# Performance work log

Measured on AMD Instinct MI355X. Metric: run time of the kernel, lower is better.

The kernel has to match this reference:

```python
import jax, jax.numpy as jnp
from jax import lax
import numpy as np

D_MODEL = 2048
BATCH = 1
SEQ = 8192
DEPTH = 1
DEC_BATCH = 128
DEC_SEQ = 1
PAST_LEN = 2048
PAGE_SIZE = 128

N_META = 16
ATTN_WIDTH = D_MODEL // 2
POOL_WIDTH = D_MODEL - ATTN_WIDTH
HEAD_DIM = 128
N_HEADS = ATTN_WIDTH // HEAD_DIM
N_KV_HEADS = 2
N_IDX_HEADS = 16
IDX_DIM = 64
TOPK_MAX = 256
POOL_WINDOWS = (2, 4, 8, 16)
N_POOL_GROUPS = len(POOL_WINDOWS)
POOL_GROUP_WIDTH = POOL_WIDTH // N_POOL_GROUPS
POOL_HIST = max(POOL_WINDOWS) - 1
D_FF = 4 * D_MODEL
ROPE_THETA = 10000.0
EPS = 1e-6
Q_BLOCK = 128
NEG = -1e30
SPLIT_SIZES = (N_HEADS * HEAD_DIM, N_KV_HEADS * HEAD_DIM, N_KV_HEADS * HEAD_DIM,
               N_IDX_HEADS * IDX_DIM, IDX_DIM, N_IDX_HEADS, POOL_WIDTH)
IN_WIDTH = sum(SPLIT_SIZES)


def rmsnorm(x, g):
    xf = x.astype(jnp.float32)
    y = xf * lax.rsqrt(jnp.mean(xf * xf, axis=-1, keepdims=True) + EPS)
    return (y * g.astype(jnp.float32)).astype(x.dtype)


def rope(x, pos):
    d = x.shape[-1]
    inv = ROPE_THETA ** (-jnp.arange(0, d, 2, dtype=jnp.float32) / d)
    ang = pos.astype(jnp.float32)[:, None] * inv[None, :]
    cos = jnp.cos(ang)[:, None, :]
    sin = jnp.sin(ang)[:, None, :]
    xf = x.astype(jnp.float32)
    x1, x2 = xf[..., : d // 2], xf[..., d // 2:]
    return jnp.concatenate([x1 * cos - x2 * sin, x1 * sin + x2 * cos], axis=-1).astype(x.dtype)


def mixer_inputs(x, pos, g_mix, w_in):
    b, t, _ = x.shape
    z = rmsnorm(x, g_mix) @ w_in
    idx = [int(v) for v in np.cumsum(SPLIT_SIZES)[:-1]]
    q, k, v, qi, ki, wi, u = jnp.split(z, idx, axis=-1)
    q = rope(q.reshape(b, t, N_HEADS, HEAD_DIM), pos)
    k = rope(k.reshape(b, t, N_KV_HEADS, HEAD_DIM), pos)
    v = v.reshape(b, t, N_KV_HEADS, HEAD_DIM)
    qi = rope(qi.reshape(b, t, N_IDX_HEADS, IDX_DIM), pos)
    ki = rope(ki[:, :, None, :], pos)[:, :, 0, :]
    wi = wi * (N_IDX_HEADS ** -0.5)
    return q, k, v, qi, ki, wi, u


def indexer_scores(q_idx, w_idx, k_idx, q_pos, k_pos):
    dots = jnp.einsum('bthd,bsd->bths', q_idx.astype(jnp.float32), k_idx.astype(jnp.float32))
    s = jnp.einsum('bths,bth->bts', jax.nn.relu(dots) * (IDX_DIM ** -0.5), w_idx.astype(jnp.float32))
    causal = k_pos[None, :] <= q_pos[:, None]
    return jnp.where(causal[None], s, NEG)


def sparse_attend(q, k_sel, v_sel, valid):
    b, t = q.shape[:2]
    qg = q.reshape(b, t, N_KV_HEADS, N_HEADS // N_KV_HEADS, HEAD_DIM).astype(jnp.float32)
    sc = jnp.einsum('btngd,btsnd->btngs', qg, k_sel.astype(jnp.float32)) * (HEAD_DIM ** -0.5)
    sc = jnp.where(valid[:, :, None, None, :], sc, NEG)
    p = jax.nn.softmax(sc, axis=-1)
    o = jnp.einsum('btngs,btsnd->btngd', p, v_sel.astype(jnp.float32))
    return o.reshape(b, t, ATTN_WIDTH).astype(q.dtype)


def gather_rows(a, idx):
    return jax.vmap(lambda ab, ib: ab[ib])(a, idx)


def prompt_attention(q, k, v, q_idx, w_idx, k_idx):
    b, t_len = q.shape[:2]
    n_blk = -(-t_len // Q_BLOCK)
    t_pad = n_blk * Q_BLOCK
    pad = t_pad - t_len
    padt = lambda a: jnp.pad(a, [(0, 0), (0, pad)] + [(0, 0)] * (a.ndim - 2))
    q, k, v, q_idx, w_idx, k_idx = (padt(a) for a in (q, k, v, q_idx, w_idx, k_idx))
    pos_pad = jnp.arange(t_pad, dtype=jnp.int32)
    top_k = min(TOPK_MAX, t_len // 4)

    def to_blocks(a):
        return jnp.moveaxis(a.reshape((b, n_blk, Q_BLOCK) + a.shape[2:]), 1, 0)

    def block(args):
        qb, qib, wb, pb = args
        sc = indexer_scores(qib, wb, k_idx, pb, pos_pad)
        sel = lax.top_k(sc, top_k)[1]
        valid = sel <= pb[None, :, None]
        return sparse_attend(qb, gather_rows(k, sel), gather_rows(v, sel), valid)

    out = lax.map(block, (to_blocks(q), to_blocks(q_idx), to_blocks(w_idx), pos_pad.reshape(n_blk, Q_BLOCK)))
    return jnp.moveaxis(out, 0, 1).reshape(b, t_pad, ATTN_WIDTH)[:, :t_len]


def sample_attention(q, k_new, v_new, q_idx, w_idx, kidx_new, pos, cache_k, cache_v, cache_kidx, page_table):
    db, s_len = q.shape[:2]
    past = page_table.shape[1] * PAGE_SIZE
    L = past + s_len
    kidx_past = cache_kidx[page_table].reshape(db, past, IDX_DIM)
    kidx_all = jnp.concatenate([kidx_past, kidx_new.astype(kidx_past.dtype)], axis=1)
    sc = indexer_scores(q_idx, w_idx, kidx_all, pos, jnp.arange(L, dtype=jnp.int32))
    sel = lax.top_k(sc, min(TOPK_MAX, L // 4))[1]
    valid = sel <= pos[None, :, None]
    in_past = sel < past
    sel_p = jnp.minimum(sel, past - 1)
    phys = jnp.take_along_axis(page_table, (sel_p // PAGE_SIZE).reshape(db, -1), axis=1).reshape(sel.shape)
    off = sel_p % PAGE_SIZE
    sel_n = jnp.clip(sel - past, 0, s_len - 1)

    def pick(cache, new):
        from_past = cache[phys, off]
        from_new = gather_rows(new, sel_n).astype(from_past.dtype)
        return jnp.where(in_past[..., None, None], from_past, from_new)

    return sparse_attend(q, pick(cache_k, k_new), pick(cache_v, v_new), valid)


def pool_mixer(u_ext, pos, w_pool, pool_scale):
    b = u_ext.shape[0]
    t = pos.shape[0]
    uf = u_ext.astype(jnp.float32)
    cs = jnp.concatenate([jnp.zeros((b, 1, POOL_WIDTH), jnp.float32), jnp.cumsum(uf, axis=1)], axis=1)
    end = cs[:, POOL_HIST + 1:]
    cur = uf[:, POOL_HIST:]
    outs = []
    for g, w in enumerate(POOL_WINDOWS):
        sl = slice(g * POOL_GROUP_WIDTH, (g + 1) * POOL_GROUP_WIDTH)
        start = cs[:, POOL_HIST + 1 - w: POOL_HIST + 1 - w + t, sl]
        cnt = jnp.minimum(w, pos + 1).astype(jnp.float32)[None, :, None]
        outs.append((end[..., sl] - start) / cnt - cur[..., sl])
    d = jnp.stack(outs, axis=2)
    y = jnp.einsum('btgc,gcd->btgd', d, w_pool.astype(jnp.float32)).reshape(b, t, POOL_WIDTH)
    return (y * pool_scale.astype(jnp.float32)).astype(u_ext.dtype)


def squared_relu_mlp(h, g_mlp, w_up, w_down):
    a = jax.nn.relu(rmsnorm(h, g_mlp) @ w_up)
    return (a * a) @ w_down


def setup_inputs(seed: int = 0) -> dict:
    key = jax.random.key(seed)
    ks = jax.random.split(key, 17)
    n_pages = PAST_LEN // PAGE_SIZE
    n_used = DEC_BATCH * n_pages
    n_phys = n_used + max(1, n_used // 4)
    nrm = lambda k, shape, scale=1.0: jax.random.normal(k, shape, jnp.float32) * scale
    perm = jax.random.permutation(ks[0], n_phys)
    page_table = perm[:n_used].reshape(DEC_BATCH, n_pages).astype(jnp.int32)
    return {
        "x_prompt": nrm(ks[1], (BATCH, SEQ, D_MODEL)),
        "x_sample": nrm(ks[2], (DEC_BATCH, DEC_SEQ, D_MODEL)),
        "cache_k": nrm(ks[3], (DEPTH, n_phys, PAGE_SIZE, N_KV_HEADS, HEAD_DIM)),
        "cache_v": nrm(ks[4], (DEPTH, n_phys, PAGE_SIZE, N_KV_HEADS, HEAD_DIM)),
        "cache_kidx": nrm(ks[5], (DEPTH, n_phys, PAGE_SIZE, IDX_DIM)),
        "state_pool": nrm(ks[6], (DEPTH, DEC_BATCH, POOL_HIST, POOL_WIDTH)),
        "page_table": page_table,
        "meta_tokens": nrm(ks[7], (N_META, D_MODEL)),
        "g_mix": 1.0 + nrm(ks[8], (DEPTH, D_MODEL), 0.02),
        "w_in": nrm(ks[9], (DEPTH, D_MODEL, IN_WIDTH), D_MODEL ** -0.5),
        "w_pool": nrm(ks[10], (DEPTH, N_POOL_GROUPS, POOL_GROUP_WIDTH, POOL_GROUP_WIDTH), POOL_GROUP_WIDTH ** -0.5),
        "pool_scale": 1.0 + nrm(ks[11], (DEPTH, POOL_WIDTH), 0.1),
        "w_out": nrm(ks[12], (DEPTH, D_MODEL, D_MODEL), D_MODEL ** -0.5),
        "g_mlp": 1.0 + nrm(ks[13], (DEPTH, D_MODEL), 0.02),
        "w_up": nrm(ks[14], (DEPTH, D_MODEL, D_FF), D_MODEL ** -0.5),
        "w_down": nrm(ks[15], (DEPTH, D_FF, D_MODEL), D_FF ** -0.5),
        "g_final": 1.0 + nrm(ks[16], (D_MODEL,), 0.02),
    }


def reference(x_prompt, x_sample, cache_k, cache_v, cache_kidx, state_pool, page_table,
              meta_tokens, g_mix, w_in, w_pool, pool_scale, w_out, g_mlp, w_up, w_down, g_final):
    b = x_prompt.shape[0]
    meta = jnp.broadcast_to(meta_tokens[None].astype(x_prompt.dtype), (b, N_META, D_MODEL))
    hp = jnp.concatenate([meta, x_prompt], axis=1)
    pos_p = jnp.arange(hp.shape[1], dtype=jnp.int32)
    hs = x_sample
    past = page_table.shape[1] * PAGE_SIZE
    pos_s = past + jnp.arange(hs.shape[1], dtype=jnp.int32)
    kp_l, vp_l, kip_l, pp_l, ks_l, vs_l, kis_l, ps_l = [], [], [], [], [], [], [], []
    for l in range(DEPTH):
        q, k, v, qi, ki, wi, u = mixer_inputs(hp, pos_p, g_mix[l], w_in[l])
        att = prompt_attention(q, k, v, qi, wi, ki)
        u_ext = jnp.concatenate([jnp.zeros((b, POOL_HIST, POOL_WIDTH), u.dtype), u], axis=1)
        pool = pool_mixer(u_ext, pos_p, w_pool[l], pool_scale[l])
        hp = hp + jnp.concatenate([att, pool], axis=-1) @ w_out[l]
        hp = hp + squared_relu_mlp(hp, g_mlp[l], w_up[l], w_down[l])
        kp_l.append(k); vp_l.append(v); kip_l.append(ki); pp_l.append(u_ext[:, -POOL_HIST:])
        q, k, v, qi, ki, wi, u = mixer_inputs(hs, pos_s, g_mix[l], w_in[l])
        att = sample_attention(q, k, v, qi, wi, ki, pos_s, cache_k[l], cache_v[l], cache_kidx[l], page_table)
        u_ext = jnp.concatenate([state_pool[l].astype(u.dtype), u], axis=1)
        pool = pool_mixer(u_ext, pos_s, w_pool[l], pool_scale[l])
        hs = hs + jnp.concatenate([att, pool], axis=-1) @ w_out[l]
        hs = hs + squared_relu_mlp(hs, g_mlp[l], w_up[l], w_down[l])
        ks_l.append(k); vs_l.append(v); kis_l.append(ki); ps_l.append(u_ext[:, -POOL_HIST:])
    y_prompt = rmsnorm(hp, g_final)[:, N_META:]
    y_sample = rmsnorm(hs, g_final)
    return (y_prompt, y_sample,
            jnp.stack(kp_l), jnp.stack(vp_l), jnp.stack(kip_l), jnp.stack(pp_l),
            jnp.stack(ks_l), jnp.stack(vs_l), jnp.stack(kis_l), jnp.stack(ps_l))
```

## Files before the change

kernel.hip:

```cpp
#include <hip/hip_runtime.h>
#include <hip/hip_cooperative_groups.h>
#include <cstdio>
#include <cstdint>
namespace cg = cooperative_groups;

namespace pg8 {
#define PG8_LAS __attribute__((address_space(3)))
typedef unsigned short bf16_t;
typedef short bf16x8 __attribute__((ext_vector_type(8)));
typedef float f32x4 __attribute__((ext_vector_type(4)));
typedef unsigned u32x4 __attribute__((ext_vector_type(4)));
constexpr int BM = 256, BK = 64, HALF = 128, HTB = HALF * BK * 2  , STAGE_BYTES = 8 * HTB, NXCD = 8, WGM = 8;

__host__ __device__ __forceinline__ int lds_byte(int r, int c) { const int st = (r >> 4) * 2 + (c >> 5), rr = r & 15, cc = c & 31, ob = rr * 64 + cc * 2; return st * 1024 + (ob ^ (((ob >> 9) & 1) << 5)); }
__host__ __device__ __forceinline__ void stage_rc(int b, int& R, int& C) { const int st = b / 1024, sb = b % 1024, swz = sb ^ (((sb >> 9) & 1) << 5); R = (st >> 1) * 16 + swz / 64; C = (st & 1) * 32 + (swz % 64) / 2; }
__host__ __device__ __forceinline__ int perm32(int rho) { const int n = rho >> 4, i = rho & 15; return 8 * (i >> 2) + 4 * n + (i & 3); }

struct Unit { int pm, pn; };
struct Gemm { const bf16_t* A; const bf16_t* Bt; int M, N, K, lda, ldb, acs; };

struct StaticOrder {
    int nM, nN, nwg, G, c, rep;
    __host__ __device__ void init(int M, int N, int G_, int c_, int rep_ = 1) { nM = M / BM; nN = N / BM; nwg = nM * nN; G = G_; c = c_; rep = rep_; }
    __host__ __device__ bool next(int i, Unit& u) const {
// ... 382 lines not shown
                        v4u a_; a_.x = pk2(v0.x, v0.y); a_.y = pk2(v0.z, v0.w); a_.z = pk2(v1.x, v1.y); a_.w = pk2(v1.z, v1.w);
                        *(v4u*)((::bf16*)(ws + WS_VB) + (size_t)r * 256 + c) = a_; }
                } else if (pn < 10) {
                    const int hd = 4 * (pn - 6) + (c0 >> 5), j0 = c0 & 31;
                    f32x4 o1[2], o2[2];
#pragma unroll
                    for (int n = 0; n < 2; ++n) { const f32x4 co = *(const f32x4*)(cs + 128 + j0 + 4 * n), si = *(const f32x4*)(cs + 160 + j0 + 4 * n), x1 = acc[ai][0][m][n], x2 = acc[ai][1][m][n];
                        o1[n] = x1 * co - x2 * si; o2[n] = x1 * si + x2 * co; }
                    f16* qi = (f16*)(ws + WS_QI) + (size_t)r * 1024 + hd * 64 + j0;
                    *(f16x8v*)qi = (f16x8v){(f16)o1[0].x, (f16)o1[0].y, (f16)o1[0].z, (f16)o1[0].w, (f16)o1[1].x, (f16)o1[1].y, (f16)o1[1].z, (f16)o1[1].w};
                    *(f16x8v*)(qi + 32) = (f16x8v){(f16)o2[0].x, (f16)o2[0].y, (f16)o2[0].z, (f16)o2[0].w, (f16)o2[1].x, (f16)o2[1].y, (f16)o2[1].z, (f16)o2[1].w};
                    if (smp) { float* q32 = (float*)(ws + WS_QI32) + (size_t)b * 1024 + hd * 64 + j0; *(f32x4*)q32 = o1[0]; *(f32x4*)(q32 + 4) = o1[1]; *(f32x4*)(q32 + 32) = o2[0]; *(f32x4*)(q32 + 36) = o2[1]; }
                } else if (pn == 10) {
                    if (wc == 0) { const int j0 = c0;
                        f32x4 o1[2], o2[2];
#pragma unroll
                        for (int n = 0; n < 2; ++n) { const f32x4 co = *(const f32x4*)(cs + 128 + j0 + 4 * n), si = *(const f32x4*)(cs + 160 + j0 + 4 * n), x1 = acc[ai][0][m][n], x2 = acc[ai][1][m][n];
                            o1[n] = x1 * co - x2 * si; o2[n] = x1 * si + x2 * co; }
                        float* kio = (smp ? out + O_KIS + (size_t)b * 64 : out + O_KIP + (size_t)r * 64) + j0; *(f32x4*)kio = o1[0]; *(f32x4*)(kio + 4) = o1[1]; *(f32x4*)(kio + 32) = o2[0]; *(f32x4*)(kio + 36) = o2[1];
                        f16* ki = (f16*)(ws + WS_KI) + (size_t)r * 64 + j0;
                        *(f16x8v*)ki = (f16x8v){(f16)o1[0].x, (f16)o1[0].y, (f16)o1[0].z, (f16)o1[0].w, (f16)o1[1].x, (f16)o1[1].y, (f16)o1[1].z, (f16)o1[1].w};
                        *(f16x8v*)(ki + 32) = (f16x8v){(f16)o2[0].x, (f16)o2[0].y, (f16)o2[0].z, (f16)o2[0].w, (f16)o2[1].x, (f16)o2[1].y, (f16)o2[1].z, (f16)o2[1].w};
                    } else if (wc == 1 && fq < 2) { float* wo = (float*)(ws + WS_WI) + (size_t)r * 16 + 8 * fq; *(f32x4*)wo = acc[ai][0][m][0] * 0.25f; *(f32x4*)(wo + 4) = acc[ai][0][m][1] * 0.25f; }
                } else {
#pragma unroll
                    for (int bj = 0; bj < 2; ++bj) { const int c = (pn - 11) * 256 + 128 * bj + c0; const f32x4 v0 = acc[ai][bj][m][0], v1 = acc[ai][bj][m][1];
                        float* uo = (float*)(ws + WS_U) + (size_t)r * 1024 + c; *(f32x4*)uo = v0; *(f32x4*)(uo + 4) = v1;
                        if (!smp && r >= TP - 15) { float* po = out + O_PP + (size_t)(r - (TP - 15)) * 1024 + c; *(f32x4*)po = v0; *(f32x4*)(po + 4) = v1; }
                        if (smp) { float* po = out + O_PS + ((size_t)b * 15 + 14) * 1024 + c; *(f32x4*)po = v0; *(f32x4*)(po + 4) = v1; } }
                }
            }
    }
};
}

template <int PMODE = 0> __device__ __forceinline__ void p3_indexer_prompt(const Args& a, LAS unsigned char* lds, int bid, int G, int tid, int wave, int lane, bool dostore = true) {
    unsigned char* ws = a.ws;
    const f16* QI = (const f16*)(ws + WS_QI); const f16* KI = (const f16*)(ws + WS_KI); const float* WI = (const float*)(ws + WS_WI); float* SC = (float*)(ws + WS_SC);
    const int r = lane & 31, hh = lane >> 5;
    constexpr int WOFF = 18 * 4096;
    constexpr int CB = 20, T = 129 * 129 + 257 * CB;
    const int lo = (int)((long)bid * T / G), hi = (int)((long)(bid + 1) * T / G);
    int q = 0, P = 0;
    while (P + CB + (q >> 1) + 1 <= lo) { P += CB + (q >> 1) + 1; ++q; }
    for (; q <= 256 && P < hi; P += CB + (q >> 1) + 1, ++q) {
        const int t0 = q * 32; const int nkb = (q >> 1) + 1;
        const int kb_lo = lo - (P + CB) > 0 ? lo - (P + CB) : 0; const int kb_end = hi - (P + CB) < nkb ? hi - (P + CB) : nkb;
        if (kb_lo >= kb_end) continue;
        {
            __syncthreads();
            int tidv = tid; asm volatile("" : "+v"(tidv));
#pragma unroll
            for (int i = 0; i < 8; ++i) { const int rr = tidv & 31, c = 2 * (8 * i + (tidv >> 6)) + ((tidv >> 5) & 1);
                const v4u v = *(const v4u*)(QI + (size_t)(t0 + rr) * 1024 + c * 8);
                *(LAS v4u*)(lds + (c * 32 + rr) * 16) = v; }
            { const float wx = WI[(size_t)(t0 + (tidv & 31)) * 16 + (tidv >> 5)]; *(LAS float*)(lds + WOFF + ((tidv >> 5) * 32 + (tidv & 31)) * 4) = wx * 0.0625f; }
            __syncthreads();
            {
                const int rr = tidv & 31, dg = tidv >> 5; const int ks = dg >> 2, h2 = (dg >> 1) & 1, e0 = (dg & 1) * 4;
                float qa[4] = {0.f, 0.f, 0.f, 0.f};
#pragma unroll 4
                for (int h = 0; h < 16; ++h) { const float wh = *(const LAS float*)(lds + WOFF + (h * 32 + rr) * 4);
                    typedef _Float16 f16x4 __attribute__((ext_vector_type(4)));
                    const f16x4 qv = *(const LAS f16x4*)(lds + ((((h * 4 + ks) * 2 + h2) * 32) + rr) * 16 + e0 * 2);
                    qa[0] = fmaf(wh, (float)qv[0], qa[0]); qa[1] = fmaf(wh, (float)qv[1], qa[1]); qa[2] = fmaf(wh, (float)qv[2], qa[2]); qa[3] = fmaf(wh, (float)qv[3], qa[3]); }
                typedef _Float16 f16x4 __attribute__((ext_vector_type(4)));
// ... 258 lines not shown

template <int CTRL> __device__ __forceinline__ float dpp_f(float v) { return __builtin_bit_cast(float, __builtin_amdgcn_update_dpp(0, __builtin_bit_cast(int, v), CTRL, 0xf, 0xf, false)); }
__device__ __forceinline__ float row16_sum(float v) {
    v += dpp_f<0xB1>(v);
    v += dpp_f<0x4E>(v);
    v += dpp_f<0x124>(v);
    v += dpp_f<0x128>(v);
    return v;
}
typedef short s16x4 __attribute__((ext_vector_type(4)));
__device__ __forceinline__ s16x4 vtr(LAS unsigned char* p) { return __builtin_bit_cast(s16x4, __builtin_amdgcn_ds_read_tr16_b64_v4i16((LAS s16x4*)p)); }
constexpr int VROW = 288;
constexpr int ATT_WAVE_LDS = 1024 + 4096 + 32 * VROW;
struct AttnPre { int sel[4]; bf16x8_t qf[4]; };
__device__ __forceinline__ void attn_prefetch(const Args& a, AttnPre& P, int t, int kvh, int lane) {
    unsigned char* ws = a.ws; const int* SEL = (const int*)(ws + WS_SEL); const bf16* QB = (const bf16*)(ws + WS_QB);
    const bool smp = t >= TP; const int b = t - TP; const int cnt = smp ? TOPK : (t + 1 < TOPK ? t + 1 : TOPK);
    const int l16 = lane & 15, c = lane >> 4;
#pragma unroll
    for (int j = 0; j < 4; ++j) { const int kidx = 64 * j + lane; int sv = SEL[(size_t)t * TOPK + kidx];
        if (smp) sv = sv < PAST ? ((const int*)a.in[6])[b * NPAGES + (sv >> 7)] * PAGE + (sv & 127) : -1;
        P.sel[j] = kidx < cnt ? sv : 0; }
#pragma unroll
    for (int ks = 0; ks < 4; ++ks) { P.qf[ks] = (bf16x8_t){0, 0, 0, 0, 0, 0, 0, 0}; if (l16 < 4) P.qf[ks] = *(const bf16x8_t*)(QB + (size_t)t * 1024 + (kvh * 4 + l16) * 128 + 32 * ks + 8 * c); }
}
template <bool SMP, int APROBE = 0> __device__ __forceinline__ void attn_unit_mfma(const Args& a, LAS unsigned char* wl, int t, int kvh, int lane, const AttnPre& P) {
    unsigned char* ws = a.ws;
    const bf16* KB = (const bf16*)(ws + WS_KB); const bf16* VB = (const bf16*)(ws + WS_VB); bf16* CAT = (bf16*)(ws + (APROBE ? WS_Z : WS_CAT));
    LAS int* lsel = (LAS int*)wl; LAS float* lsc = (LAS float*)(wl + 1024); LAS unsigned char* vst = wl + 5120;
    const int cnt = SMP ? TOPK : (t + 1 < TOPK ? t + 1 : TOPK);
    const int l16 = lane & 15, c = lane >> 4;
    const int b = t - TP;
#pragma unroll
    for (int j = 0; j < 4; ++j) lsel[64 * j + lane] = P.sel[j];
    const float* ck = a.in[2] + kvh * 128; const float* cv = a.in[3] + kvh * 128;
    const float* nk = a.out + O_KS + (size_t)b * 256 + kvh * 128; const float* nv = a.out + O_VS + (size_t)b * 256 + kvh * 128;
    const char* ckb = (const char*)ck; const char* cvb = (const char*)cv;
    const long long dnk = (long long)((uintptr_t)nk - (uintptr_t)ck), dnv = (long long)((uintptr_t)nv - (uintptr_t)cv);
    bf16x8_t qf[4];
#pragma unroll
    for (int ks = 0; ks < 4; ++ks) qf[ks] = P.qf[ks];
    LDS_WAIT();
    const bf16* kbase = KB + kvh * 128 + 8 * c;
#define ATT_LOADK(kf, gp) do { _Pragma("unroll") for (int bb = 0; bb < 4; ++bb) { const int s_ = lsel[16 * (4 * (gp) + bb) + l16]; \
        if (!SMP) { const bf16* kr_ = kbase + (size_t)s_ * 256; _Pragma("unroll") for (int ks = 0; ks < 4; ++ks) kf[bb][ks] = *(const bf16x8_t*)(kr_ + 32 * ks); } \
        else { const float* kr_ = (const float*)(ckb + (s_ >= 0 ? (long long)s_ * 1024 : dnk)) + 8 * c; \
            _Pragma("unroll") for (int ks = 0; ks < 4; ++ks) { const f32x4 x_ = *(const f32x4*)(kr_ + 32 * ks), y_ = *(const f32x4*)(kr_ + 32 * ks + 4); \
                v4u pk_; pk_.x = pk2(x_.x, x_.y); pk_.y = pk2(x_.z, x_.w); pk_.z = pk2(y_.x, y_.y); pk_.w = pk2(y_.z, y_.w); kf[bb][ks] = __builtin_bit_cast(bf16x8_t, pk_); } } } } while (0)
#define ATT_QK(kf, gp) do { _Pragma("unroll") for (int bb = 0; bb < 4; ++bb) { f32x4 acc_ = {0.f, 0.f, 0.f, 0.f}; \
        _Pragma("unroll") for (int ks = 0; ks < 4; ++ks) acc_ = __builtin_amdgcn_mfma_f32_16x16x32_bf16(kf[bb][ks], qf[ks], acc_, 0, 0, 0); \
        const int k0_ = 16 * (4 * (gp) + bb) + 4 * c; \
        acc_.x = k0_ < cnt ? acc_.x : -INFINITY; acc_.y = k0_ + 1 < cnt ? acc_.y : -INFINITY; acc_.z = k0_ + 2 < cnt ? acc_.z : -INFINITY; acc_.w = k0_ + 3 < cnt ? acc_.w : -INFINITY; \
        if (l16 < 4) *(LAS f32x4*)(lsc + l16 * 256 + k0_) = acc_; } } while (0)
    const bf16* vbase = VB + kvh * 128 + 8 * l16;
#define ATT_LOADV(vr, st_) do { _Pragma("unroll") for (int i = 0; i < 8; ++i) { const int s_ = lsel[32 * (st_) + c + 4 * i]; \
        if (!SMP) vr[i] = *(const bf16x8_t*)(vbase + (size_t)s_ * 256); \
        else { const float* vp_ = (const float*)(cvb + (s_ >= 0 ? (long long)s_ * 1024 : dnv)) + 8 * l16; const f32x4 x_ = *(const f32x4*)vp_, y_ = *(const f32x4*)(vp_ + 4); \
            v4u pk_; pk_.x = pk2(x_.x, x_.y); pk_.y = pk2(x_.z, x_.w); pk_.z = pk2(y_.x, y_.y); pk_.w = pk2(y_.z, y_.w); vr[i] = __builtin_bit_cast(bf16x8_t, pk_); } } } while (0)
    bf16x8_t vr0[8], vr1[8];
    if constexpr (!SMP && APROBE == 3) { ATT_LOADV(vr0, 0); ATT_LOADV(vr1, 1); }
    else if constexpr (!SMP) {
      const bf16* kbase2 = KB + kvh * 128 + 8 * l16;
#define ATT_LOADKR(kr, st_) do { _Pragma("unroll") for (int i = 0; i < 8; ++i) { const int s_ = lsel[32 * (st_) + c + 4 * i]; kr[i] = *(const bf16x8_t*)(kbase2 + (size_t)s_ * 256); } } while (0)
#define ATT_QKS(kr, st_, DOLOAD) do { \
        _Pragma("unroll") for (int i = 0; i < 8; ++i) *(LAS bf16x8_t*)(vst + (c + 4 * i) * VROW + 16 * l16) = kr[i]; \
        if (DOLOAD) ATT_LOADKR(kr, (st_) + 2); \
        LDS_WAIT(); \
        _Pragma("unroll") for (int kb2 = 0; kb2 < 2; ++kb2) { f32x4 acc_ = {0.f, 0.f, 0.f, 0.f}; \
            _Pragma("unroll") for (int ks = 0; ks < 4; ++ks) { const bf16x8_t af_ = *(const LAS bf16x8_t*)(vst + (16 * kb2 + l16) * VROW + 64 * ks + 16 * c); \
                acc_ = __builtin_amdgcn_mfma_f32_16x16x32_bf16(af_, qf[ks], acc_, 0, 0, 0); } \
            const int k0_ = 32 * (st_) + 16 * kb2 + 4 * c; \
            acc_.x = k0_ < cnt ? acc_.x : -INFINITY; acc_.y = k0_ + 1 < cnt ? acc_.y : -INFINITY; acc_.z = k0_ + 2 < cnt ? acc_.z : -INFINITY; acc_.w = k0_ + 3 < cnt ? acc_.w : -INFINITY; \
            if (l16 < 4) *(LAS f32x4*)(lsc + l16 * 256 + k0_) = acc_; } \
        LDS_WAIT(); } while (0)
      bf16x8_t kr0[8], kr1[8];
      ATT_LOADKR(kr0, 0); ATT_LOADKR(kr1, 1);
#pragma unroll 1
      for (int st = 0; st < 8; st += 2) {
          if (st == 6) { ATT_LOADV(vr0, 0); ATT_LOADV(vr1, 1); }
          ATT_QKS(kr0, st, st + 2 < 8);
          ATT_QKS(kr1, st + 1, st + 3 < 8); }
#undef ATT_LOADKR
#undef ATT_QKS
    }
    else {
#pragma unroll 1
      for (int gp = 0; gp < 4; ++gp) { bf16x8_t kfA[4][4]; ATT_LOADK(kfA, gp); ATT_QK(kfA, gp); }
      ATT_LOADV(vr0, 0); ATT_LOADV(vr1, 1); }
#undef ATT_LOADK
#undef ATT_QK
    LDS_WAIT();
    float lsum[4];
    { const int g = lane >> 4, i16 = lane & 15; LAS f32x4* ps = (LAS f32x4*)(lsc + g * 256 + 16 * i16);
      f32x4 pv[4]; float m = -INFINITY;
#pragma unroll
      for (int j = 0; j < 4; ++j) { pv[j] = ps[j]; m = fmaxf(m, fmaxf(fmaxf(pv[j].x, pv[j].y), fmaxf(pv[j].z, pv[j].w))); }
// ... 11 lines not shown
    for (int db = 0; db < 8; ++db) oacc[db] = (f32x4){0.f, 0.f, 0.f, 0.f};
    LAS unsigned char* trp = vst + (4 * c + (l16 >> 2)) * VROW + 8 * (l16 & 3);
#define ATT_PV(vr, st, vnext, DOLOAD) do { \
        _Pragma("unroll") for (int i = 0; i < 8; ++i) *(LAS bf16x8_t*)(vst + (c + 4 * i) * VROW + 16 * l16) = vr[i]; \
        if (DOLOAD) ATT_LOADV(vnext, (st) + 2); \
        bf16x8_t pf = (bf16x8_t){0, 0, 0, 0, 0, 0, 0, 0}; \
        if (l16 < 4) { const f32x4 p0 = *(const LAS f32x4*)(lsc + l16 * 256 + 32 * (st) + 4 * c), p1 = *(const LAS f32x4*)(lsc + l16 * 256 + 32 * (st) + 16 + 4 * c); \
            v4u pk; pk.x = pk2(p0.x, p0.y); pk.y = pk2(p0.z, p0.w); pk.z = pk2(p1.x, p1.y); pk.w = pk2(p1.z, p1.w); pf = __builtin_bit_cast(bf16x8_t, pk); } \
        LDS_WAIT(); \
        _Pragma("unroll") for (int db = 0; db < 8; ++db) { const s16x4 lo = vtr(trp + 32 * db), hi = vtr(trp + 16 * VROW + 32 * db); \
            const bf16x8_t vf = (bf16x8_t){lo[0], lo[1], lo[2], lo[3], hi[0], hi[1], hi[2], hi[3]}; \
            oacc[db] = __builtin_amdgcn_mfma_f32_16x16x32_bf16(pf, vf, oacc[db], 0, 0, 0); } \
        LDS_WAIT(); } while (0)
#pragma unroll 1
    for (int st = 0; st < (APROBE == 4 ? 2 : 8); st += 2) {
        ATT_PV(vr0, st, vr0, st + 2 < 8);
        ATT_PV(vr1, st + 1, vr1, st + 3 < 8);
    }
#undef ATT_PV
#undef ATT_LOADV
    LAS unsigned short* obuf = (LAS unsigned short*)lsc;
    if (c == 0) {
        const float i0 = 1.f / lsum[0], i1 = 1.f / lsum[1], i2 = 1.f / lsum[2], i3 = 1.f / lsum[3];
#pragma unroll
        for (int db = 0; db < 8; ++db) { obuf[0 * 128 + 16 * db + l16] = (unsigned short)f2bf(oacc[db].x * i0); obuf[1 * 128 + 16 * db + l16] = (unsigned short)f2bf(oacc[db].y * i1);
            obuf[2 * 128 + 16 * db + l16] = (unsigned short)f2bf(oacc[db].z * i2); obuf[3 * 128 + 16 * db + l16] = (unsigned short)f2bf(oacc[db].w * i3); } }
    LDS_WAIT();
    { const v4u o = *(const LAS v4u*)((LAS unsigned char*)obuf + c * 256 + 16 * l16);
      *(v4u*)(CAT + (size_t)t * 2048 + (kvh * 4 + c) * 128 + 8 * l16) = o; }
    LDS_WAIT();
}
template <int APROBE = 0> __device__ __forceinline__ void p5_attn(const Args& a, LAS unsigned char* lds, int bid, int G, int wave, int lane) {
    LAS unsigned char* wl = lds + wave * ATT_WAVE_LDS;
    constexpr int AW = CONV_IN_ATTN ? 7 : 8;
    int kvh, hw, nhw;
    if ((G & 7) == 0) { kvh = (bid >> 2) & 1; hw = ((bid >> 3) * 4 + (bid & 3)) * AW + wave; nhw = (G / 2) * AW; }
    else { kvh = bid & 1; hw = (bid >> 1) * AW + wave; nhw = ((G + 1 - kvh) >> 1) * AW; if (nhw == 0) { nhw = 1; } }
#ifndef DYN_ROUNDS
#define DYN_ROUNDS 1
#endif
    const int NSTAT = ((SEQ + DB) / nhw - DYN_ROUNDS) * nhw;
    unsigned* ticket = (unsigned*)(a.ws + WS_CTL) + 2048 + 64 * kvh;
#define ATT_ROW(i) (((i) >= DB && (i) < 2 * DB) ? TP + ((i) - DB) : NMETA + ((i) < DB ? (i) : (i) - DB))
    if (CONV_IN_ATTN && wave == 7) {
        LAS float* scr = (LAS float*)(lds + 8 * ATT_WAVE_LDS);
        LAS float* scr2 = scr + 64 * 33;
        for (int cit = bid; cit < CV_N; cit += 2 * G) { if (cit + G < CV_N) conv_pair(a, scr, scr2, cit, cit + G, lane); else conv_item(a, scr, cit, lane); }
    } else {
        AttnPre P;
        if (hw < NSTAT) attn_prefetch(a, P, ATT_ROW(hw), kvh, lane);
        for (int it = hw; it < NSTAT; it += nhw) {
            const int t = ATT_ROW(it);
            const AttnPre C = P; const int nx = it + nhw;
            if (nx < NSTAT) attn_prefetch(a, P, ATT_ROW(nx), kvh, lane);
            if (t >= TP) attn_unit_mfma<true, APROBE>(a, wl, t, kvh, lane, C); else attn_unit_mfma<false, APROBE>(a, wl, t, kvh, lane, C); }
    }
    for (;;) {
        unsigned tk = 0u; if (lane == 0) tk = __hip_atomic_fetch_add(ticket, 1u, __ATOMIC_RELAXED, __HIP_MEMORY_SCOPE_AGENT);
        const int it = NSTAT + (int)__builtin_amdgcn_readfirstlane(tk);
        if (it >= SEQ + DB) break;
        const int t = ATT_ROW(it); AttnPre C; attn_prefetch(a, C, t, kvh, lane);
        if (t >= TP) attn_unit_mfma<true, APROBE>(a, wl, t, kvh, lane, C); else attn_unit_mfma<false, APROBE>(a, wl, t, kvh, lane, C); }
#undef ATT_ROW
}
template <int W> __device__ __forceinline__ void dpool_block16(const float* U, bf16* DP, int r0, int c4) {
    f32x4 v[31], P[32];
#pragma unroll
    for (int i = 0; i < 31; ++i) v[i] = (i >= 16 - W) ? *((const f32x4*)(U + (size_t)(r0 - 15 + i) * 1024) + c4) : (f32x4){0.f, 0.f, 0.f, 0.f};
    P[0] = (f32x4){0.f, 0.f, 0.f, 0.f};
#pragma unroll
    for (int i = 0; i < 31; ++i) P[i + 1] = P[i] + v[i];
#pragma unroll
    for (int t = 0; t < 16; ++t) { const f32x4 d = (P[16 + t] - P[16 + t - W]) * (1.0f / W) - v[15 + t];
        *((unsigned long long*)(DP + (size_t)(r0 + t) * 1024) + c4) = (unsigned long long)pk2(d.x, d.y) | ((unsigned long long)pk2(d.z, d.w) << 32); }
}
__device__ __forceinline__ void p5_dpool(const Args& a, int bid, int G, int tid) {
    unsigned char* ws = a.ws;
    const float* U = (const float*)(ws + WS_U); bf16* DP = (bf16*)(ws + WS_DPOOL); const float* SP = a.in[5];
    for (int e = bid * 512 + tid; e < (SEQ / 16) * 256; e += G * 512) { const int rb = e >> 8, c4 = e & 255; const int grp = c4 >> 6; const int r0 = NMETA + 16 * rb;
        if (grp == 0) dpool_block16<2>(U, DP, r0, c4); else if (grp == 1) dpool_block16<4>(U, DP, r0, c4); else if (grp == 2) dpool_block16<8>(U, DP, r0, c4); else dpool_block16<16>(U, DP, r0, c4); }
    for (int e = bid * 512 + tid; e < (MP - TP) * 256; e += G * 512) { const int r = TP + (e >> 8), c4 = e & 255; const int grp = c4 >> 6; const int w = 2 << grp;
        f32x4 d = {0.f, 0.f, 0.f, 0.f};
        if (r < MR) { const int b = r - TP; const f32x4 cur = *((const f32x4*)(U + (size_t)r * 1024) + c4); f32x4 sum = cur;
            for (int j = 1; j < w; ++j) sum += *((const f32x4*)(SP + ((size_t)b * 15 + (15 - j)) * 1024) + c4);
            d = sum / (float)w - cur; }
        *((unsigned long long*)(DP + (size_t)r * 1024) + c4) = (unsigned long long)pk2(d.x, d.y) | ((unsigned long long)pk2(d.z, d.w) << 32); }
}
__device__ __forceinline__ void rms_row_to_f32(const float* xrow, const float* gain, float* orow, int lane) {
    const f32x4* xr = (const f32x4*)xrow + lane; const f32x4* gr = (const f32x4*)gain + lane;
    f32x4 v[8]; float s = 0.f;
#pragma unroll
    for (int j = 0; j < 8; ++j) { v[j] = xr[64 * j]; s += (v[j].x * v[j].x + v[j].y * v[j].y) + (v[j].z * v[j].z + v[j].w * v[j].w); }
    const float rstd = 1.f / sqrtf(wave_sum(s) * (1.f / DM) + EPS);
#pragma unroll
    for (int j = 0; j < 8; ++j) { const f32x4 g = gr[64 * j]; *((f32x4*)orow + lane + 64 * j) = v[j] * rstd * g; }
}

template <int NB, int MODE  >
__device__ __forceinline__ void small_gemm_item(const bf16* A, int lda, const bf16* Bt, int ldb, int n0, int k_lo, int k_hi, float* outF, bf16* outH, int ldo, int wave, int lane) {
    const int fr = lane & 15, fq = lane >> 4;
    const bf16* ap = A + (size_t)(16 * wave + fr) * lda + k_lo + 8 * fq;
    const bf16* bp = Bt + (size_t)(n0 + fr) * ldb + k_lo + 8 * fq;
    f32x4 acc[NB];
#pragma unroll
    for (int c = 0; c < NB; ++c) acc[c] = (f32x4){0.f, 0.f, 0.f, 0.f};
#pragma unroll 8
    for (int k = k_lo; k < k_hi; k += 32) {
        const bf16x8_t af = *(const bf16x8_t*)ap; ap += 32;
#pragma unroll
        for (int c = 0; c < NB; ++c) { const bf16x8_t bfv = *(const bf16x8_t*)(bp + (size_t)16 * c * ldb); acc[c] = __builtin_amdgcn_mfma_f32_16x16x32_bf16(bfv, af, acc[c], 0, 0, 0); }
        bp += 32;
    }
    const int row = 16 * wave + fr;
#pragma unroll
    for (int c = 0; c < NB; ++c) { const int col = n0 + 16 * c + 4 * fq;
        if (MODE == 0) *(f32x4*)(outF + (size_t)row * ldo + col) = acc[c];
        else { float v0 = fmaxf(acc[c].x, 0.f), v1 = fmaxf(acc[c].y, 0.f), v2 = fmaxf(acc[c].z, 0.f), v3 = fmaxf(acc[c].w, 0.f);
            unsigned long long o = (unsigned long long)pk2(v0 * v0, v1 * v1) | ((unsigned long long)pk2(v2 * v2, v3 * v3) << 32);
            *(unsigned long long*)(outH + (size_t)row * ldo + col) = o; } }
// ... 154 lines not shown
#ifndef GREP
#define GREP 0
#endif
#define GR(k) ((((GREP) >> (k)) & 1) ? 2 : 1)
#define REPS(k) for (int rep_ = 0; rep_ < ((((DUPMASK) >> (k)) & 1) ? 2 : 1); ++rep_)
    if (IN(0)) REPS(0) { p0_prep(a, lds, gw, NGW, wave, lane); __syncthreads(); } SEAM(0);
    if (IN(1)) REPS(1) { pg8::Gemm g{(const pg8::bf16_t*)(ws + WS_XN), (const pg8::bf16_t*)(ws + WS_WIN), MP, NZ, DM, DM, DM, 0}; pg8::StaticOrder S; S.init(MP, NZ, G, bid);
        pg8::EpiIn E{a.out, ws};
        pg8::gemm_phase<pg8::EpiIn, pg8::StaticOrder, PG8_ALIGN, PG8_SP2>(lds, g, S, E); } SEAM(2);
#ifndef SUB3
#define SUB3 7
#endif
#ifndef SUB3DUP
#define SUB3DUP 0
#endif
#ifndef PMODE2
#define PMODE2 0
#endif
    if (IN(3)) {         p3_indexer_prompt<0>(a, lds, bid, G, tid, wave, lane, true); __syncthreads();
        if (SUB3DUP & 1) { p3_indexer_prompt<PMODE2>(a, lds, bid, G, tid, wave, lane, false); __syncthreads(); }
        for (int r3 = 0; r3 < ((SUB3DUP & 2) ? 2 : 1); ++r3) { p3_indexer_sample(a, lds, gw, NGW, wave, lane); }
        for (int r3 = 0; r3 < ((SUB3DUP & 4) ? 2 : 1); ++r3) p5_dpool(a, bid, G, tid); __syncthreads(); } SEAM(3);
    if (IN(4)) REPS(4) {
        { pg8::Gemm g{(const pg8::bf16_t*)(ws + WS_DPOOL), (const pg8::bf16_t*)(ws + WS_WPOOL), MP, 1024, 256, 1024, 256, 256}; pg8::StaticOrder S; S.init(MP, 1024, G, bid, GR(6));
          pg8::EpiBf16<0> E{(pg8::bf16_t*)(ws + WS_CAT), 2048, 1024, a.in[11]};
          pg8::gemm_phase<pg8::EpiBf16<0>, pg8::StaticOrder, PG8_ALIGN, PG8_SP2>(lds, g, S, E); }
        p4_topk(a, lds, gw, NGW, wave, lane); __syncthreads(); } SEAM(4);
#ifndef APROBE2
#define APROBE2 0
#endif
    if (IN(5)) { p5_attn<0>(a, lds, bid, G, wave, lane); __syncthreads(); if (APROBE2) { p5_attn<APROBE2>(a, lds, bid, G, wave, lane); __syncthreads(); } } SEAM(6);
    constexpr int R0 = NMETA;
    if (IN(7)) REPS(7) { pg8::Gemm g{(const pg8::bf16_t*)(ws + WS_CAT) + (size_t)R0 * DM, (const pg8::bf16_t*)(ws + WS_WOUT), SEQ, DM, DM, DM, DM, 0}; pg8::StaticOrder S; S.init(SEQ, DM, G, bid, GR(7));
        pg8::EpiRes E{(float*)(ws + WS_H1) + (size_t)R0 * DM, a.in[0]};
        pg8::gemm_phase<pg8::EpiRes, pg8::StaticOrder, PG8_ALIGN, PG8_SP2>(lds, g, S, E);
        for (int it = bid; it < 256; it += G) { const int ct = it & 63, sp = it >> 6;
            small_gemm_ksplit<512, 0>((const bf16*)(ws + WS_CAT) + (size_t)TP * DM, DM, (const bf16*)(ws + WS_WOUT), DM, 32 * ct, 512 * sp, (float*)(ws + WS_PS1) + (size_t)sp * DB * DM, nullptr, DM, lds, tid, wave, lane); }
    } SEAM(7);
    if (IN(8)) REPS(8) { float* H1 = (float*)(ws + WS_H1); bf16* XN = (bf16*)(ws + WS_XN);
        for (int m = gw; m < SEQ + DB; m += NGW) { const int r = R0 + m;
            if (m < SEQ) rms_row_to_bf16(H1 + (size_t)r * DM, a.in[13], XN + (size_t)r * DM, lane);
            else rms_row_slabs<true>(a.in[1] + (size_t)(m - SEQ) * DM, (const float*)(ws + WS_PS1), m - SEQ, a.in[13], H1 + (size_t)r * DM, XN + (size_t)r * DM, nullptr, lane); } } SEAM(8);
    if (IN(9)) REPS(9) { pg8::Gemm g{(const pg8::bf16_t*)(ws + WS_XN) + (size_t)R0 * DM, (const pg8::bf16_t*)(ws + WS_WUP), SEQ, DFF, DM, DM, DM, 0}; pg8::StaticOrder S; S.init(SEQ, DFF, G, bid, GR(9));
        pg8::EpiBf16<1> E{(pg8::bf16_t*)(ws + WS_ACT) + (size_t)R0 * DFF, DFF, 0, nullptr};
        pg8::gemm_phase<pg8::EpiBf16<1>, pg8::StaticOrder, PG8_ALIGN, PG8_SP2>(lds, g, S, E);
        for (int it = bid; it < 256; it += G)
            small_gemm_ksplit<2048, 1>((const bf16*)(ws + WS_XN) + (size_t)TP * DM, DM, (const bf16*)(ws + WS_WUP), DM, 32 * it, 0, nullptr, (bf16*)(ws + WS_ACT) + (size_t)TP * DFF, DFF, lds, tid, wave, lane);
    } SEAM(9);
    if (IN(10)) REPS(10) { pg8::Gemm g{(const pg8::bf16_t*)(ws + WS_ACT) + (size_t)R0 * DFF, (const pg8::bf16_t*)(ws + WS_WDN), SEQ, DM, DFF, DFF, DFF, 0}; pg8::StaticOrder S; S.init(SEQ, DM, G, bid, GR(10));
        pg8::EpiRes E{(float*)(ws + WS_H2) + (size_t)R0 * DM, (const float*)(ws + WS_H1) + (size_t)R0 * DM};
        pg8::gemm_phase<pg8::EpiRes, pg8::StaticOrder, PG8_ALIGN, PG8_SP2>(lds, g, S, E);
        for (int it = bid; it < 256; it += G) { const int ct = it & 63, sp = it >> 6;
            small_gemm_ksplit<2048, 0>((const bf16*)(ws + WS_ACT) + (size_t)TP * DFF, DFF, (const bf16*)(ws + WS_WDN), DFF, 32 * ct, 2048 * sp, (float*)(ws + WS_PS2) + (size_t)sp * DB * DM, nullptr, DM, lds, tid, wave, lane); }
    } SEAM(10);
    if (IN(11)) REPS(11) { const float* H2 = (const float*)(ws + WS_H2); const float* H1 = (const float*)(ws + WS_H1);
        for (int m = gw; m < SEQ + DB; m += NGW) { const int r = R0 + m;
            if (m < SEQ) rms_row_to_f32(H2 + (size_t)r * DM, a.in[16], a.out + O_YP + (size_t)m * DM, lane);
            else rms_row_slabs<false>(H1 + (size_t)r * DM, (const float*)(ws + WS_PS2), m - SEQ, a.in[16], nullptr, nullptr, a.out + O_YS + (size_t)(m - SEQ) * DM, lane); } }
#undef IN
#undef SEAM
}

extern "C" void kernel_launch(void* const* d_in, const int* in_sizes, int n_in, void* d_out, int out_size, void* d_ws, size_t ws_size, hipStream_t stream) {
    static int grid = 0;
    if (grid == 0) {
        if (n_in != 17 || (size_t)out_size != O_END || ws_size < WS_END) { fprintf(stderr, "kernel_launch: unexpected shapes: n_in %d out_size %d (want %zu) ws %zu (want >= %zu)\n", n_in, out_size, (size_t)O_END, ws_size, (size_t)WS_END); grid = -1; return; }
        int dev = 0, cus = 0, per_cu = 0;
        if (hipGetDevice(&dev) != hipSuccess || hipDeviceGetAttribute(&cus, hipDeviceAttributeMultiprocessorCount, dev) != hipSuccess) { grid = -1; return; }
        if (hipFuncSetAttribute((const void*)mk_fwd, hipFuncAttributeMaxDynamicSharedMemorySize, LDS_BYTES) != hipSuccess) { fprintf(stderr, "kernel_launch: hipFuncSetAttribute failed\n"); grid = -1; return; }
        if (hipOccupancyMaxActiveBlocksPerMultiprocessor(&per_cu, (const void*)mk_fwd, 512, LDS_BYTES) != hipSuccess || per_cu < 1) { fprintf(stderr, "kernel_launch: occupancy query says %d\n", per_cu); grid = -1; return; }
        grid = cus;
        fprintf(stderr, "kernel_launch: grid %d (cus %d, per_cu %d)\n", grid, cus, per_cu);
    }
    if (grid < 0) return;
    Args a{};
    for (int i = 0; i < 17; ++i) a.in[i] = (const float*)d_in[i];
    a.out = (float*)d_out; a.ws = (unsigned char*)d_ws;
#if MK_ONE_LAUNCH
    a.ph_lo = 0; a.ph_hi = NPH;
    if (hipMemsetAsync((char*)d_ws + WS_CTL, 0, 65536, stream) != hipSuccess) { fprintf(stderr, "kernel_launch: memset failed\n"); return; }
    void* args[] = {&a};
    hipError_t e = hipLaunchCooperativeKernel((const void*)mk_fwd, dim3(grid), dim3(512), args, LDS_BYTES, stream);
    if (e != hipSuccess) fprintf(stderr, "kernel_launch: cooperative launch failed: %s (grid %d)\n", hipGetErrorString(e), grid);
#else
    for (int p = 0; p < NPH; ++p) { a.ph_lo = p; a.ph_hi = p + 1; hipLaunchKernelGGL(mk_fwd, dim3(grid), dim3(512), LDS_BYTES, stream, a); }
#endif
}
```

Before: 1.259 ms.

## Store prompt residual stream in bf16 and rebalance attention/conv waves

```diff
diff --git a/kernel.hip b/kernel.hip
--- a/kernel.hip
+++ b/kernel.hip
@@ -438,6 +438,26 @@
             }
     }
 };
+template <bool RBF> struct EpiResB {
+    static constexpr bool PERM = true, AFTER_DRAIN = false;
+    bf16_t* C; const void* R;
+    __device__ __forceinline__ void operator()(const f32x4 (&acc)[2][2][4][2], const Unit& u, int wr, int wc, int fr, int fq) const {
+        const int row0 = u.pm * BM + wr * 64 + fr, col0 = u.pn * BM + wc * 32 + 8 * fq;
+#pragma unroll
+        for (int ai = 0; ai < 2; ++ai)
+#pragma unroll
+            for (int m = 0; m < 4; ++m) { const size_t off = (size_t)(row0 + ai * HALF + m * 16) * 2048 + col0;
+#pragma unroll
+                for (int bj = 0; bj < 2; ++bj) { f32x4 r0, r1;
+                    if (RBF) { const u32x4 rb = *(const u32x4*)((const bf16_t*)R + off + bj * HALF);
+                        r0 = (f32x4){__builtin_bit_cast(float, rb.x << 16), __builtin_bit_cast(float, rb.x & 0xffff0000u), __builtin_bit_cast(float, rb.y << 16), __builtin_bit_cast(float, rb.y & 0xffff0000u)};
+                        r1 = (f32x4){__builtin_bit_cast(float, rb.z << 16), __builtin_bit_cast(float, rb.z & 0xffff0000u), __builtin_bit_cast(float, rb.w << 16), __builtin_bit_cast(float, rb.w & 0xffff0000u)}; }
+                    else { r0 = *(const f32x4*)((const float*)R + off + bj * HALF); r1 = *(const f32x4*)((const float*)R + off + bj * HALF + 4); }
+                    const f32x4 h0 = acc[ai][bj][m][0] + r0, h1 = acc[ai][bj][m][1] + r1;
+                    u32x4 w; w.x = cvt_pk_bf16(h0[0], h0[1]); w.y = cvt_pk_bf16(h0[2], h0[3]); w.z = cvt_pk_bf16(h1[0], h1[1]); w.w = cvt_pk_bf16(h1[2], h1[3]);
+                    *(u32x4*)(C + off + bj * HALF) = w; } }
+    }
+};
 }
 
 template <int PMODE = 0> __device__ __forceinline__ void p3_indexer_prompt(const Args& a, LAS unsigned char* lds, int bid, int G, int tid, int wave, int lane, bool dostore = true) {
@@ -762,7 +782,7 @@
     const int l16 = lane & 15, c = lane >> 4;
     const int b = t - TP;
 #pragma unroll
-    for (int j = 0; j < 4; ++j) lsel[64 * j + lane] = P.sel[j];
+    for (int j = 0; j < 4; ++j) { const int kidx_ = 64 * j + lane, w_ = kidx_ & 31; lsel[(kidx_ & ~31) + 8 * (w_ & 3) + (w_ >> 2)] = P.sel[j]; }
     const float* ck = a.in[2] + kvh * 128; const float* cv = a.in[3] + kvh * 128;
     const float* nk = a.out + O_KS + (size_t)b * 256 + kvh * 128; const float* nv = a.out + O_VS + (size_t)b * 256 + kvh * 128;
     const char* ckb = (const char*)ck; const char* cvb = (const char*)cv;
@@ -772,7 +792,7 @@
     for (int ks = 0; ks < 4; ++ks) qf[ks] = P.qf[ks];
     LDS_WAIT();
     const bf16* kbase = KB + kvh * 128 + 8 * c;
-#define ATT_LOADK(kf, gp) do { _Pragma("unroll") for (int bb = 0; bb < 4; ++bb) { const int s_ = lsel[16 * (4 * (gp) + bb) + l16]; \
+#define ATT_LOADK(kf, gp) do { _Pragma("unroll") for (int bb = 0; bb < 4; ++bb) { const int k_ = 16 * (4 * (gp) + bb) + l16, w_ = k_ & 31; const int s_ = lsel[(k_ & ~31) + 8 * (w_ & 3) + (w_ >> 2)]; \
         if (!SMP) { const bf16* kr_ = kbase + (size_t)s_ * 256; _Pragma("unroll") for (int ks = 0; ks < 4; ++ks) kf[bb][ks] = *(const bf16x8_t*)(kr_ + 32 * ks); } \
         else { const float* kr_ = (const float*)(ckb + (s_ >= 0 ? (long long)s_ * 1024 : dnk)) + 8 * c; \
             _Pragma("unroll") for (int ks = 0; ks < 4; ++ks) { const f32x4 x_ = *(const f32x4*)(kr_ + 32 * ks), y_ = *(const f32x4*)(kr_ + 32 * ks + 4); \
@@ -783,7 +803,7 @@
         acc_.x = k0_ < cnt ? acc_.x : -INFINITY; acc_.y = k0_ + 1 < cnt ? acc_.y : -INFINITY; acc_.z = k0_ + 2 < cnt ? acc_.z : -INFINITY; acc_.w = k0_ + 3 < cnt ? acc_.w : -INFINITY; \
         if (l16 < 4) *(LAS f32x4*)(lsc + l16 * 256 + k0_) = acc_; } } while (0)
     const bf16* vbase = VB + kvh * 128 + 8 * l16;
-#define ATT_LOADV(vr, st_) do { _Pragma("unroll") for (int i = 0; i < 8; ++i) { const int s_ = lsel[32 * (st_) + c + 4 * i]; \
+#define ATT_LOADV(vr, st_) do { _Pragma("unroll") for (int i = 0; i < 8; ++i) { const int s_ = lsel[32 * (st_) + 8 * c + i]; \
         if (!SMP) vr[i] = *(const bf16x8_t*)(vbase + (size_t)s_ * 256); \
         else { const float* vp_ = (const float*)(cvb + (s_ >= 0 ? (long long)s_ * 1024 : dnv)) + 8 * l16; const f32x4 x_ = *(const f32x4*)vp_, y_ = *(const f32x4*)(vp_ + 4); \
             v4u pk_; pk_.x = pk2(x_.x, x_.y); pk_.y = pk2(x_.z, x_.w); pk_.z = pk2(y_.x, y_.y); pk_.w = pk2(y_.z, y_.w); vr[i] = __builtin_bit_cast(bf16x8_t, pk_); } } } while (0)
@@ -791,7 +811,7 @@
     if constexpr (!SMP && APROBE == 3) { ATT_LOADV(vr0, 0); ATT_LOADV(vr1, 1); }
     else if constexpr (!SMP) {
       const bf16* kbase2 = KB + kvh * 128 + 8 * l16;
-#define ATT_LOADKR(kr, st_) do { _Pragma("unroll") for (int i = 0; i < 8; ++i) { const int s_ = lsel[32 * (st_) + c + 4 * i]; kr[i] = *(const bf16x8_t*)(kbase2 + (size_t)s_ * 256); } } while (0)
+#define ATT_LOADKR(kr, st_) do { _Pragma("unroll") for (int i = 0; i < 8; ++i) { const int s_ = lsel[32 * (st_) + 8 * c + i]; kr[i] = *(const bf16x8_t*)(kbase2 + (size_t)s_ * 256); } } while (0)
 #define ATT_QKS(kr, st_, DOLOAD) do { \
         _Pragma("unroll") for (int i = 0; i < 8; ++i) *(LAS bf16x8_t*)(vst + (c + 4 * i) * VROW + 16 * l16) = kr[i]; \
         if (DOLOAD) ATT_LOADKR(kr, (st_) + 2); \
@@ -869,20 +889,23 @@
 }
 template <int APROBE = 0> __device__ __forceinline__ void p5_attn(const Args& a, LAS unsigned char* lds, int bid, int G, int wave, int lane) {
     LAS unsigned char* wl = lds + wave * ATT_WAVE_LDS;
-    constexpr int AW = CONV_IN_ATTN ? 7 : 8;
+#ifndef CONVW_
+#define CONVW_ 2
+#endif
+    constexpr int CONVW = CONV_IN_ATTN ? CONVW_ : 0, AW = 8 - CONVW;
     int kvh, hw, nhw;
     if ((G & 7) == 0) { kvh = (bid >> 2) & 1; hw = ((bid >> 3) * 4 + (bid & 3)) * AW + wave; nhw = (G / 2) * AW; }
     else { kvh = bid & 1; hw = (bid >> 1) * AW + wave; nhw = ((G + 1 - kvh) >> 1) * AW; if (nhw == 0) { nhw = 1; } }
 #ifndef DYN_ROUNDS
-#define DYN_ROUNDS 1
+#define DYN_ROUNDS 2
 #endif
     const int NSTAT = ((SEQ + DB) / nhw - DYN_ROUNDS) * nhw;
     unsigned* ticket = (unsigned*)(a.ws + WS_CTL) + 2048 + 64 * kvh;
 #define ATT_ROW(i) (((i) >= DB && (i) < 2 * DB) ? TP + ((i) - DB) : NMETA + ((i) < DB ? (i) : (i) - DB))
-    if (CONV_IN_ATTN && wave == 7) {
-        LAS float* scr = (LAS float*)(lds + 8 * ATT_WAVE_LDS);
-        LAS float* scr2 = scr + 64 * 33;
-        for (int cit = bid; cit < CV_N; cit += 2 * G) { if (cit + G < CV_N) conv_pair(a, scr, scr2, cit, cit + G, lane); else conv_item(a, scr, cit, lane); }
+    if (wave >= AW) {
+        const int cw = wave - AW;
+        LAS float* scr = (LAS float*)(lds + 8 * ATT_WAVE_LDS + cw * 2 * 8448); LAS float* scr2 = scr + 64 * 33;
+        for (int cit = bid + 2 * G * cw; cit < CV_N; cit += 2 * G * CONVW) { if (cit + G < CV_N) conv_pair(a, scr, scr2, cit, cit + G, lane); else conv_item(a, scr, cit, lane); }
     } else {
         AttnPre P;
         if (hw < NSTAT) attn_prefetch(a, P, ATT_ROW(hw), kvh, lane);
@@ -922,6 +945,22 @@
             for (int j = 1; j < w; ++j) sum += *((const f32x4*)(SP + ((size_t)b * 15 + (15 - j)) * 1024) + c4);
             d = sum / (float)w - cur; }
         *((unsigned long long*)(DP + (size_t)r * 1024) + c4) = (unsigned long long)pk2(d.x, d.y) | ((unsigned long long)pk2(d.z, d.w) << 32); }
+}
+template <bool OUT_BF16>
+__device__ __forceinline__ void rms_rowbf(const bf16* xrow, const float* gain, bf16* obf, float* of32, int lane) {
+    float v[4][8]; float s = 0.f;
+#pragma unroll
+    for (int j = 0; j < 4; ++j) { const v4u rb = *((const v4u*)xrow + lane + 64 * j);
+        v[j][0] = __builtin_bit_cast(float, rb.x << 16); v[j][1] = __builtin_bit_cast(float, rb.x & 0xffff0000u); v[j][2] = __builtin_bit_cast(float, rb.y << 16); v[j][3] = __builtin_bit_cast(float, rb.y & 0xffff0000u);
+        v[j][4] = __builtin_bit_cast(float, rb.z << 16); v[j][5] = __builtin_bit_cast(float, rb.z & 0xffff0000u); v[j][6] = __builtin_bit_cast(float, rb.w << 16); v[j][7] = __builtin_bit_cast(float, rb.w & 0xffff0000u);
+#pragma unroll
+        for (int e = 0; e < 8; ++e) s += v[j][e] * v[j][e]; }
+    const float rstd = 1.f / sqrtf(wave_sum(s) * (1.f / DM) + EPS);
+#pragma unroll
+    for (int j = 0; j < 4; ++j) { const f32x4 g0 = *((const f32x4*)gain + 2 * (lane + 64 * j)), g1 = *((const f32x4*)gain + 2 * (lane + 64 * j) + 1);
+        const float o0 = v[j][0] * rstd * g0.x, o1 = v[j][1] * rstd * g0.y, o2 = v[j][2] * rstd * g0.z, o3 = v[j][3] * rstd * g0.w, o4 = v[j][4] * rstd * g1.x, o5 = v[j][5] * rstd * g1.y, o6 = v[j][6] * rstd * g1.z, o7 = v[j][7] * rstd * g1.w;
+        if (OUT_BF16) { v4u o; o.x = pk2(o0, o1); o.y = pk2(o2, o3); o.z = pk2(o4, o5); o.w = pk2(o6, o7); *((v4u*)obf + lane + 64 * j) = o; }
+        else { *((f32x4*)of32 + 2 * (lane + 64 * j)) = (f32x4){o0, o1, o2, o3}; *((f32x4*)of32 + 2 * (lane + 64 * j) + 1) = (f32x4){o4, o5, o6, o7}; } }
 }
 __device__ __forceinline__ void rms_row_to_f32(const float* xrow, const float* gain, float* orow, int lane) {
     const f32x4* xr = (const f32x4*)xrow + lane; const f32x4* gr = (const f32x4*)gain + lane;
@@ -1142,14 +1181,14 @@
     if (IN(5)) { p5_attn<0>(a, lds, bid, G, wave, lane); __syncthreads(); if (APROBE2) { p5_attn<APROBE2>(a, lds, bid, G, wave, lane); __syncthreads(); } } SEAM(6);
     constexpr int R0 = NMETA;
     if (IN(7)) REPS(7) { pg8::Gemm g{(const pg8::bf16_t*)(ws + WS_CAT) + (size_t)R0 * DM, (const pg8::bf16_t*)(ws + WS_WOUT), SEQ, DM, DM, DM, DM, 0}; pg8::StaticOrder S; S.init(SEQ, DM, G, bid, GR(7));
-        pg8::EpiRes E{(float*)(ws + WS_H1) + (size_t)R0 * DM, a.in[0]};
-        pg8::gemm_phase<pg8::EpiRes, pg8::StaticOrder, PG8_ALIGN, PG8_SP2>(lds, g, S, E);
+        pg8::EpiResB<false> E{(pg8::bf16_t*)(ws + WS_H1) + (size_t)R0 * DM, a.in[0]};
+        pg8::gemm_phase<pg8::EpiResB<false>, pg8::StaticOrder, PG8_ALIGN, PG8_SP2>(lds, g, S, E);
         for (int it = bid; it < 256; it += G) { const int ct = it & 63, sp = it >> 6;
             small_gemm_ksplit<512, 0>((const bf16*)(ws + WS_CAT) + (size_t)TP * DM, DM, (const bf16*)(ws + WS_WOUT), DM, 32 * ct, 512 * sp, (float*)(ws + WS_PS1) + (size_t)sp * DB * DM, nullptr, DM, lds, tid, wave, lane); }
     } SEAM(7);
     if (IN(8)) REPS(8) { float* H1 = (float*)(ws + WS_H1); bf16* XN = (bf16*)(ws + WS_XN);
         for (int m = gw; m < SEQ + DB; m += NGW) { const int r = R0 + m;
-            if (m < SEQ) rms_row_to_bf16(H1 + (size_t)r * DM, a.in[13], XN + (size_t)r * DM, lane);
+            if (m < SEQ) rms_rowbf<true>((const bf16*)(ws + WS_H1) + (size_t)r * DM, a.in[13], XN + (size_t)r * DM, nullptr, lane);
             else rms_row_slabs<true>(a.in[1] + (size_t)(m - SEQ) * DM, (const float*)(ws + WS_PS1), m - SEQ, a.in[13], H1 + (size_t)r * DM, XN + (size_t)r * DM, nullptr, lane); } } SEAM(8);
     if (IN(9)) REPS(9) { pg8::Gemm g{(const pg8::bf16_t*)(ws + WS_XN) + (size_t)R0 * DM, (const pg8::bf16_t*)(ws + WS_WUP), SEQ, DFF, DM, DM, DM, 0}; pg8::StaticOrder S; S.init(SEQ, DFF, G, bid, GR(9));
         pg8::EpiBf16<1> E{(pg8::bf16_t*)(ws + WS_ACT) + (size_t)R0 * DFF, DFF, 0, nullptr};
@@ -1158,14 +1197,14 @@
             small_gemm_ksplit<2048, 1>((const bf16*)(ws + WS_XN) + (size_t)TP * DM, DM, (const bf16*)(ws + WS_WUP), DM, 32 * it, 0, nullptr, (bf16*)(ws + WS_ACT) + (size_t)TP * DFF, DFF, lds, tid, wave, lane);
     } SEAM(9);
     if (IN(10)) REPS(10) { pg8::Gemm g{(const pg8::bf16_t*)(ws + WS_ACT) + (size_t)R0 * DFF, (const pg8::bf16_t*)(ws + WS_WDN), SEQ, DM, DFF, DFF, DFF, 0}; pg8::StaticOrder S; S.init(SEQ, DM, G, bid, GR(10));
-        pg8::EpiRes E{(float*)(ws + WS_H2) + (size_t)R0 * DM, (const float*)(ws + WS_H1) + (size_t)R0 * DM};
-        pg8::gemm_phase<pg8::EpiRes, pg8::StaticOrder, PG8_ALIGN, PG8_SP2>(lds, g, S, E);
+        pg8::EpiResB<true> E{(pg8::bf16_t*)(ws + WS_H2) + (size_t)R0 * DM, (const pg8::bf16_t*)(ws + WS_H1) + (size_t)R0 * DM};
+        pg8::gemm_phase<pg8::EpiResB<true>, pg8::StaticOrder, PG8_ALIGN, PG8_SP2>(lds, g, S, E);
         for (int it = bid; it < 256; it += G) { const int ct = it & 63, sp = it >> 6;
             small_gemm_ksplit<2048, 0>((const bf16*)(ws + WS_ACT) + (size_t)TP * DFF, DFF, (const bf16*)(ws + WS_WDN), DFF, 32 * ct, 2048 * sp, (float*)(ws + WS_PS2) + (size_t)sp * DB * DM, nullptr, DM, lds, tid, wave, lane); }
     } SEAM(10);
     if (IN(11)) REPS(11) { const float* H2 = (const float*)(ws + WS_H2); const float* H1 = (const float*)(ws + WS_H1);
         for (int m = gw; m < SEQ + DB; m += NGW) { const int r = R0 + m;
-            if (m < SEQ) rms_row_to_f32(H2 + (size_t)r * DM, a.in[16], a.out + O_YP + (size_t)m * DM, lane);
+            if (m < SEQ) rms_rowbf<false>((const bf16*)(ws + WS_H2) + (size_t)r * DM, a.in[16], nullptr, a.out + O_YP + (size_t)m * DM, lane);
             else rms_row_slabs<false>(H1 + (size_t)r * DM, (const float*)(ws + WS_PS2), m - SEQ, a.in[16], nullptr, nullptr, a.out + O_YS + (size_t)(m - SEQ) * DM, lane); } }
 #undef IN
 #undef SEAM
```

After: 1.215 ms. 1.04x faster.
